# Kernel optimization log

Measured on AMD Instinct MI355X. Metric: run time of the kernel, lower is better.

The kernel has to match this reference:

```python
import math
import jax, jax.numpy as jnp
from jax import lax
import numpy as np

D_MODEL = 1024
BATCH = 2
SEQ = 16384
DEPTH = 2
DEC_BATCH = 2
DEC_SEQ = 8192

N_META = 16
GRID_W = 64
QUERY_BLOCK = 128
ROPE_THETA = 10000.0
NORM_EPS = 1e-6
A_HEADS = 8
A_KV_HEADS = 2
A_HEAD_DIM = 64
B_HEADS = 4
B_HEAD_DIM = 64
B_V_DIM = 2 * B_HEAD_DIM
C_HEADS = 4
C_NOPE = 128
C_ROPE = 64
C_V = 128
C_Q_LORA = 256
C_KV_LORA = 128
N_BRANCH = 3
D_FF = 4 * D_MODEL
IN_SPLITS = (
    A_HEADS * A_HEAD_DIM, A_KV_HEADS * A_HEAD_DIM, A_KV_HEADS * A_HEAD_DIM,
    2 * B_HEADS * B_HEAD_DIM, 2 * B_HEADS * B_HEAD_DIM, B_HEADS * B_V_DIM,
    C_Q_LORA, C_KV_LORA, C_ROPE,
    N_BRANCH * D_MODEL,
)
IN_COLS = sum(IN_SPLITS)


F32 = jnp.float32


def rms_norm(x, g):
    xf = x.astype(F32)
    y = xf * lax.rsqrt(jnp.mean(xf * xf, axis=-1, keepdims=True) + NORM_EPS)
    return (y * g.astype(F32)).astype(x.dtype)


def rope(x, pos):
    d = x.shape[-1]
    half = d // 2
    inv = ROPE_THETA ** (-2.0 * jnp.arange(half, dtype=F32) / d)
    ang = pos[:, None] * inv[None, :]
    cos = jnp.cos(ang)[:, None, :]
    sin = jnp.sin(ang)[:, None, :]
    xf = x.astype(F32)
    x1, x2 = xf[..., :half], xf[..., half:]
    return jnp.concatenate([x1 * cos - x2 * sin, x2 * cos + x1 * sin], axis=-1).astype(x.dtype)


def axial_rope(x, row, col):
    h = x.shape[-1] // 2
    return jnp.concatenate([rope(x[..., :h], row), rope(x[..., h:], col)], axis=-1)


def token_positions(n_tokens):
    rows = n_tokens // GRID_W
    row = jnp.concatenate([jnp.full((N_META,), -1.0, F32),
                           jnp.repeat(jnp.arange(rows, dtype=F32), GRID_W)])
    col = jnp.concatenate([jnp.arange(N_META, dtype=F32),
                           jnp.tile(jnp.arange(GRID_W, dtype=F32), rows)])
    lin = jnp.arange(N_META + n_tokens, dtype=F32)
    return row, col, lin


def sweep_query_blocks(block_fn, q_args):
    head = block_fn(*[a[:, :N_META] for a in q_args])

    def split(a):
        rest = a[:, N_META:]
        nblk = rest.shape[1] // QUERY_BLOCK
        rest = rest.reshape(rest.shape[0], nblk, QUERY_BLOCK, *rest.shape[2:])
        return jnp.moveaxis(rest, 1, 0)

    body = lax.map(lambda args: block_fn(*args), tuple(split(a) for a in q_args))
    body = jnp.moveaxis(body, 0, 1)
    body = body.reshape(body.shape[0], -1, *body.shape[3:])
    return jnp.concatenate([head, body], axis=1)


def mixer_gqa(q, k, v, row, col, g_q, g_k):
    bsz, n, _ = q.shape
    grp = A_HEADS // A_KV_HEADS
    q = axial_rope(rms_norm(q.reshape(bsz, n, A_HEADS, A_HEAD_DIM), g_q), row, col)
    k = axial_rope(rms_norm(k.reshape(bsz, n, A_KV_HEADS, A_HEAD_DIM), g_k), row, col)
    v = v.reshape(bsz, n, A_KV_HEADS, A_HEAD_DIM)
    scale = A_HEAD_DIM ** -0.5

    def block(qb):
        qg = qb.reshape(qb.shape[0], qb.shape[1], A_KV_HEADS, grp, A_HEAD_DIM)
        s = jnp.einsum('bqhgd,bkhd->bhgqk', qg, k, preferred_element_type=F32) * scale
        p = jax.nn.softmax(s, axis=-1).astype(v.dtype)
        o = jnp.einsum('bhgqk,bkhd->bqhgd', p, v)
        return o.reshape(qb.shape[0], qb.shape[1], A_HEADS, A_HEAD_DIM)

    o = sweep_query_blocks(block, (q,))
    return o.reshape(bsz, n, A_HEADS * A_HEAD_DIM)


def mixer_diff(q, k, v, lin, g_q, g_k, lq1, lk1, lq2, lk2, g_sub, lam_init):
    bsz, n, _ = q.shape
    q = rms_norm(q.reshape(bsz, n, B_HEADS, 2, B_HEAD_DIM), g_q)
    k = rms_norm(k.reshape(bsz, n, B_HEADS, 2, B_HEAD_DIM), g_k)
    q1, q2 = q[..., 0, :], q[..., 1, :]
    k1, k2 = k[..., 0, :], k[..., 1, :]
    v = v.reshape(bsz, n, B_HEADS, B_V_DIM)
    lam = (jnp.exp(jnp.sum(lq1.astype(F32) * lk1.astype(F32)))
           - jnp.exp(jnp.sum(lq2.astype(F32) * lk2.astype(F32))) + lam_init)
    slopes = 2.0 ** (-8.0 * jnp.arange(1, B_HEADS + 1, dtype=F32) / B_HEADS)
    scale = B_HEAD_DIM ** -0.5

    def block(q1b, q2b, qpos):
        dist = jnp.abs(qpos[0][:, None] - lin[None, :])
        bias = -slopes[:, None, None] * dist[None]
        s1 = jnp.einsum('bqhd,bkhd->bhqk', q1b, k1, preferred_element_type=F32) * scale + bias
        s2 = jnp.einsum('bqhd,bkhd->bhqk', q2b, k2, preferred_element_type=F32) * scale + bias
        pdiff = jax.nn.softmax(s1, axis=-1) - lam * jax.nn.softmax(s2, axis=-1)
        return jnp.einsum('bhqk,bkhe->bqhe', pdiff.astype(v.dtype), v)

    o = sweep_query_blocks(block, (q1, q2, lin[None]))
    o = rms_norm(o, g_sub) * (1.0 - lam_init)
    return o.reshape(bsz, n, B_HEADS * B_V_DIM)


def mixer_mla(cq, ckv, kpe, lin, g_qa, w_qb, g_kva, w_kvb, g_q, g_k):
    bsz, n, _ = cq.shape
    q = (rms_norm(cq, g_qa) @ w_qb).reshape(bsz, n, C_HEADS, C_NOPE + C_ROPE)
    kv = (rms_norm(ckv, g_kva) @ w_kvb).reshape(bsz, n, C_HEADS, C_NOPE + C_V)
    k_nope, v = kv[..., :C_NOPE], kv[..., C_NOPE:]
    kpe = jnp.broadcast_to(kpe[:, :, None, :], (bsz, n, C_HEADS, C_ROPE))
    k = jnp.concatenate([k_nope, kpe], axis=-1)
    q = rms_norm(q, g_q)
    k = rms_norm(k, g_k)
    q = jnp.concatenate([q[..., :C_NOPE], rope(q[..., C_NOPE:], lin)], axis=-1)
    k = jnp.concatenate([k[..., :C_NOPE], rope(k[..., C_NOPE:], lin)], axis=-1)
    scale = (C_NOPE + C_ROPE) ** -0.5

    def block(qb):
        s = jnp.einsum('bqhd,bkhd->bhqk', qb, k, preferred_element_type=F32) * scale
        p = jax.nn.softmax(s, axis=-1).astype(v.dtype)
        return jnp.einsum('bhqk,bkhe->bqhe', p, v)

    o = sweep_query_blocks(block, (q,))
    return o.reshape(bsz, n, C_HEADS * C_V)


def layer(x, pos, l, p):
    row, col, lin = pos
    bsz, n, _ = x.shape
    h = rms_norm(x, p['attn_norm_g'][l])
    z = h @ p['w_in'][l]
    cuts = [int(c) for c in np.cumsum(IN_SPLITS)[:-1]]
    qa, ka, va, qb, kb, vb, cq, ckv, ckpe, gates = jnp.split(z, cuts, axis=-1)
    lam_init = 0.8 - 0.6 * math.exp(-0.3 * l)

    oa = mixer_gqa(qa, ka, va, row, col, p['a_q_norm_g'][l], p['a_k_norm_g'][l])
    ob = mixer_diff(qb, kb, vb, lin, p['b_q_norm_g'][l], p['b_k_norm_g'][l],
                    p['b_lambda_q1'][l], p['b_lambda_k1'][l], p['b_lambda_q2'][l],
                    p['b_lambda_k2'][l], p['b_subln_g'][l], lam_init)
    oc = mixer_mla(cq, ckv, ckpe, lin, p['c_q_a_norm_g'][l], p['c_w_q_b'][l],
                   p['c_kv_a_norm_g'][l], p['c_w_kv_b'][l], p['c_q_norm_g'][l], p['c_k_norm_g'][l])

    g = jax.nn.sigmoid((gates + p['b_gate'][l]).astype(F32)).astype(x.dtype)
    g = g.reshape(bsz, n, N_BRANCH, D_MODEL)
    merged = (g[:, :, 0] * (oa @ p['w_branch_a'][l])
              + g[:, :, 1] * (ob @ p['w_branch_b'][l])
              + g[:, :, 2] * (oc @ p['w_branch_c'][l]))
    x = x + merged @ p['w_out'][l]

    h2 = rms_norm(x, p['mlp_norm_g'][l])
    x = x + jnp.square(jax.nn.relu(h2 @ p['w_up'][l])) @ p['w_down'][l]
    return x


def trunk(x, meta_tokens, p):
    bsz, n_tokens, _ = x.shape
    pos = token_positions(n_tokens)
    meta = jnp.broadcast_to(meta_tokens.astype(x.dtype)[None], (bsz, N_META, D_MODEL))
    h = jnp.concatenate([meta, x], axis=1)
    for l in range(DEPTH):
        h = layer(h, pos, l, p)
    return h[:, N_META:]


def setup_inputs(seed: int = 0) -> dict:
    key = jax.random.key(seed)
    ks = jax.random.split(key, 32)

    def nrm(k, shape, scale):
        return scale * jax.random.normal(k, shape, F32)

    def gain(k, shape):
        return 1.0 + 0.02 * jax.random.normal(k, shape, F32)

    L = DEPTH
    return {
        'x_prompt': nrm(ks[0], (BATCH, SEQ, D_MODEL), 1.0),
        'x_sample': nrm(ks[1], (DEC_BATCH, DEC_SEQ, D_MODEL), 1.0),
        'meta_tokens': nrm(ks[2], (N_META, D_MODEL), 1.0),
        'attn_norm_g': gain(ks[3], (L, D_MODEL)),
        'w_in': nrm(ks[4], (L, D_MODEL, IN_COLS), D_MODEL ** -0.5),
        'b_gate': nrm(ks[5], (L, N_BRANCH * D_MODEL), 0.02),
        'a_q_norm_g': gain(ks[6], (L, A_HEAD_DIM)),
        'a_k_norm_g': gain(ks[7], (L, A_HEAD_DIM)),
        'b_q_norm_g': gain(ks[8], (L, B_HEAD_DIM)),
        'b_k_norm_g': gain(ks[9], (L, B_HEAD_DIM)),
        'b_lambda_q1': nrm(ks[10], (L, B_HEAD_DIM), 0.1),
        'b_lambda_k1': nrm(ks[11], (L, B_HEAD_DIM), 0.1),
        'b_lambda_q2': nrm(ks[12], (L, B_HEAD_DIM), 0.1),
        'b_lambda_k2': nrm(ks[13], (L, B_HEAD_DIM), 0.1),
        'b_subln_g': gain(ks[14], (L, B_V_DIM)),
        'c_q_a_norm_g': gain(ks[15], (L, C_Q_LORA)),
        'c_w_q_b': nrm(ks[16], (L, C_Q_LORA, C_HEADS * (C_NOPE + C_ROPE)), C_Q_LORA ** -0.5),
        'c_kv_a_norm_g': gain(ks[17], (L, C_KV_LORA)),
        'c_w_kv_b': nrm(ks[18], (L, C_KV_LORA, C_HEADS * (C_NOPE + C_V)), C_KV_LORA ** -0.5),
        'c_q_norm_g': gain(ks[19], (L, C_NOPE + C_ROPE)),
        'c_k_norm_g': gain(ks[20], (L, C_NOPE + C_ROPE)),
        'w_branch_a': nrm(ks[21], (L, A_HEADS * A_HEAD_DIM, D_MODEL), (A_HEADS * A_HEAD_DIM) ** -0.5),
        'w_branch_b': nrm(ks[22], (L, B_HEADS * B_V_DIM, D_MODEL), (B_HEADS * B_V_DIM) ** -0.5),
        'w_branch_c': nrm(ks[23], (L, C_HEADS * C_V, D_MODEL), (C_HEADS * C_V) ** -0.5),
        'w_out': nrm(ks[24], (L, D_MODEL, D_MODEL), D_MODEL ** -0.5),
        'mlp_norm_g': gain(ks[25], (L, D_MODEL)),
        'w_up': nrm(ks[26], (L, D_MODEL, D_FF), D_MODEL ** -0.5),
        'w_down': nrm(ks[27], (L, D_FF, D_MODEL), D_FF ** -0.5),
    }


def reference(x_prompt, x_sample, meta_tokens, attn_norm_g, w_in, b_gate,
              a_q_norm_g, a_k_norm_g, b_q_norm_g, b_k_norm_g,
              b_lambda_q1, b_lambda_k1, b_lambda_q2, b_lambda_k2, b_subln_g,
              c_q_a_norm_g, c_w_q_b, c_kv_a_norm_g, c_w_kv_b, c_q_norm_g, c_k_norm_g,
              w_branch_a, w_branch_b, w_branch_c, w_out, mlp_norm_g, w_up, w_down):
    p = dict(attn_norm_g=attn_norm_g, w_in=w_in, b_gate=b_gate,
             a_q_norm_g=a_q_norm_g, a_k_norm_g=a_k_norm_g,
             b_q_norm_g=b_q_norm_g, b_k_norm_g=b_k_norm_g,
             b_lambda_q1=b_lambda_q1, b_lambda_k1=b_lambda_k1,
             b_lambda_q2=b_lambda_q2, b_lambda_k2=b_lambda_k2, b_subln_g=b_subln_g,
             c_q_a_norm_g=c_q_a_norm_g, c_w_q_b=c_w_q_b,
             c_kv_a_norm_g=c_kv_a_norm_g, c_w_kv_b=c_w_kv_b,
             c_q_norm_g=c_q_norm_g, c_k_norm_g=c_k_norm_g,
             w_branch_a=w_branch_a, w_branch_b=w_branch_b, w_branch_c=w_branch_c,
             w_out=w_out, mlp_norm_g=mlp_norm_g, w_up=w_up, w_down=w_down)
    y_prompt = trunk(x_prompt, meta_tokens, p)
    y_sample = trunk(x_sample, meta_tokens, p)
    return (y_prompt, y_sample)
```

## Files before the change

### kernel.hip

```cpp
#include <hip/hip_runtime.h>
#include <hip/hip_cooperative_groups.h>
#include <cstdint>
#include <cstdio>
namespace cg = cooperative_groups;
#define NOPIPE_AB 1
#define FLATQ 1
namespace pg8 {
#define PG8_LAS __attribute__((address_space(3)))
typedef unsigned short bf16_t;
typedef short bf16x8 __attribute__((ext_vector_type(8)));
typedef float f32x4 __attribute__((ext_vector_type(4)));
typedef unsigned u32x4 __attribute__((ext_vector_type(4)));
constexpr int BM = 256, BK = 64, HALF = 128, HTB = HALF * BK * 2  , STAGE_BYTES = 8 * HTB, NXCD = 8, WGM = 8;

__host__ __device__ __forceinline__ int lds_byte(int r, int c) { const int st = (r >> 4) * 2 + (c >> 5), rr = r & 15, cc = c & 31, ob = rr * 64 + cc * 2; return st * 1024 + (ob ^ (((ob >> 9) & 1) << 5)); }
__host__ __device__ __forceinline__ void stage_rc(int b, int& R, int& C) { const int st = b / 1024, sb = b % 1024, swz = sb ^ (((sb >> 9) & 1) << 5); R = (st >> 1) * 16 + swz / 64; C = (st & 1) * 32 + (swz % 64) / 2; }
__host__ __device__ __forceinline__ int perm32(int rho) { const int n = rho >> 4, i = rho & 15; return 8 * (i >> 2) + 4 * n + (i & 3); }

struct Unit { int pm, pn, z; };
struct Gemm { const bf16_t* A; const bf16_t* Bt; int K; size_t zsA, zsB; };

template <class Epi, class Sched, bool ALIGN_EPI = false, bool SP2 = false>
__device__ __forceinline__ void gemm_phase(PG8_LAS unsigned char* lds, const Gemm g, const Sched& S, const Epi& E, const int wv  ) {
    int tid_; asm volatile("v_mbcnt_lo_u32_b32 %0, -1, 0\n\tv_mbcnt_hi_u32_b32 %0, -1, %0" : "=v"(tid_)); tid_ += wv * 64;
// ... 370 lines not shown
#pragma unroll
            for (int k = 0; k < HC; ++k) { const int c1 = C0 + 2 * HC * b + k, c2 = c1 + HC; float x1[8], x2[8];
                ld8(c1 < W0 / 8 ? s0 + 8 * c1 : s1 + 8 * (c1 - W0 / 8), x1); ld8(c2 < W0 / 8 ? s0 + 8 * c2 : s1 + 8 * (c2 - W0 / 8), x2);
#pragma unroll
                for (int e = 0; e < 8; ++e) { const int j = 8 * k + e; const float inv = ROPE == 1 ? inv64(2 * j) : inv64(j); float sn, cs; sincos_ang(pos * inv, sn, cs);
                    const float y1 = x1[e] * rs * gain[8 * c1 + e], y2 = x2[e] * rs * gain[8 * c2 + e]; x1[e] = y1 * cs - y2 * sn; x2[e] = y2 * cs + y1 * sn; }
                st8(dst + 8 * c1, x1); st8(dst + 8 * c2, x2); } }
    }
}
template <int W> DI void transpose_task(const bf16_t* src, bf16_t* dstT, int row) {
#pragma unroll 2
    for (int c = 0; c < W / 8; ++c) { const u32x4 r = *(const u32x4*)(src + 8 * c);
#pragma unroll
        for (int i = 0; i < 4; ++i) { dstT[(size_t)(8 * c + 2 * i) * RA + row] = (bf16_t)(r[i] & 0xffffu); dstT[(size_t)(8 * c + 2 * i + 1) * RA + row] = (bf16_t)(r[i] >> 16); } }
}
struct RowPos { float lin, row, col; };
DI RowPos row_pos(const Chunk& ck, int r) {
    const int li = r >= ck.rows_per_seq() ? r - ck.rows_per_seq() : r; RowPos p;
    if (li < ck.n) { p.lin = (float)(li + 16); p.row = (float)(li >> 6); p.col = (float)(li & 63); }
    else if (li < ck.n + 16) { p.lin = (float)(li - ck.n); p.row = -1.f; p.col = (float)(li - ck.n); }
    else { p.lin = 0.f; p.row = 0.f; p.col = 0.f; }
    return p;
}

DI void ew1_phase(const Params& p, const Chunk& ck, int l, int gw, int NGW, int lane) {
    unsigned char* ws = p.ws; asm volatile("" : "+s"(ws));
    const bf16_t* ZM = (const bf16_t*)(ws + WS_ZM); bf16_t* QKV = (bf16_t*)(ws + WS_QKV);
    bf16_t* CQN = (bf16_t*)(ws + WS_SM + SM_CQN); bf16_t* CKVN = (bf16_t*)(ws + WS_SM + SM_CKVN); bf16_t* KPE = (bf16_t*)(ws + WS_SM + SM_KPE);
    const int nrb = ck.rows() / 64; const float QS = 0.125f * LOG2E;
    for (int w = gw; w < nrb * 34; w += NGW) {
        const int rb = w / 34, task = w % 34, row = rb * 64 + lane;
        const bf16_t* z = ZM + (size_t)row * ZM_LD; const RowPos ps = row_pos(ck, row);
        if (task < 8) { const int h = task; norm_task<64, 64, 1>(z + 64 * h, z, p.in[6] + l * 64, QS, QKV + QA_O + ((size_t)h * RA + row) * 64, ps.row, ps.col); }
        else if (task < 10) { const int h = task - 8; norm_task<64, 64, 1>(z + 512 + 64 * h, z, p.in[7] + l * 64, 1.f, QKV + KA_O + ((size_t)h * RA + row) * 64, ps.row, ps.col); }
        else if (task < 12) { const int h = task - 10; transpose_task<64>(z + 640 + 64 * h, QKV + VA_O + (size_t)h * 64 * RA, row); }
        else if (task < 20) { const int hm = task - 12; norm_task<64, 64, 0>(z + 768 + 64 * hm, z, p.in[8] + l * 64, QS, QKV + QB_O + ((size_t)hm * RA + row) * 64, 0.f, 0.f); }
        else if (task < 28) { const int hm = task - 20; norm_task<64, 64, 0>(z + 1280 + 64 * hm, z, p.in[9] + l * 64, 1.f, QKV + KB_O + ((size_t)hm * RA + row) * 64, 0.f, 0.f); }
        else if (task < 32) { const int h = task - 28; transpose_task<128>(z + 1792 + 128 * h, QKV + VB_O + (size_t)h * 128 * RA, row); }
        else if (task == 32) { norm_task<256, 256, 0>(z + 2304, z, p.in[15] + l * 256, 1.f, CQN + (size_t)row * 256, 0.f, 0.f); }
        else { norm_task<128, 128, 0>(z + 2560, z, p.in[17] + l * 128, 1.f, CKVN + (size_t)row * 128, 0.f, 0.f);
#pragma unroll
            for (int c = 0; c < 8; ++c) *(u32x4*)(KPE + (size_t)row * 64 + 8 * c) = *(const u32x4*)(z + 2688 + 8 * c); }
    }
}
DI void ew2_phase(const Params& p, const Chunk& ck, int l, int gw, int NGW, int lane) {
    unsigned char* ws = p.ws; asm volatile("" : "+s"(ws));
    const bf16_t* QCR = (const bf16_t*)(ws + WS_ZM + OFF_QCR); const bf16_t* KVR = (const bf16_t*)(ws + WS_ZM + OFF_KVR); const bf16_t* KPE = (const bf16_t*)(ws + WS_SM + SM_KPE);
    bf16_t* QKV = (bf16_t*)(ws + WS_QKV);
    const int nrb = ck.rows() / 64; const float QS = 0.07216878364870322f * LOG2E;
    for (int w = gw; w < nrb * 12; w += NGW) {
        const int rb = w / 12, task = w % 12, row = rb * 64 + lane; const RowPos ps = row_pos(ck, row);
        if (task < 4) { const int h = task; norm_task<192, 192, 2>(QCR + (size_t)row * 768 + 192 * h, QCR, p.in[19] + l * 192, QS, QKV + QC_O + ((size_t)h * RA + row) * 192, ps.lin, 0.f); }
        else if (task < 8) { const int h = task - 4; norm_task<192, 128, 2>(KVR + (size_t)row * 1024 + 256 * h, KPE + (size_t)row * 64, p.in[20] + l * 192, 1.f, QKV + KC_O + ((size_t)h * RA + row) * 192, ps.lin, 0.f); }
        else { const int h = task - 8; transpose_task<128>(KVR + (size_t)row * 1024 + 256 * h + 128, QKV + VC_O + (size_t)h * 128 * RA, row); }
    }
}
DI void ew3_phase(const Params& p, const Chunk& ck, int l, bool last, int gw, int NGW, int lane) {
    unsigned char* ws = p.ws; asm volatile("" : "+s"(ws));
    bf16_t* O1 = (bf16_t*)(ws + WS_ZM) + 1 * OSLOT; const bf16_t* O2 = (const bf16_t*)(ws + WS_ZM) + 3 * OSLOT;
    const float d1 = wave_sum(p.in[10][l * 64 + lane] * p.in[11][l * 64 + lane], lane), d2 = wave_sum(p.in[12][l * 64 + lane] * p.in[13][l * 64 + lane], lane);
    int lz = l; asm volatile("" : "+s"(lz));
    const float lam_init = __uint_as_float(lz == 0 ? 0x3e4ccccdu : 0x3eb60549u)  , lam = expf(d1) - expf(d2) + lam_init, osc = 1.f - lam_init;
    const float* gs = p.in[14] + l * 128;
    const int nrb = ck.rows() / 64;
    for (int w = gw; w < nrb * 4; w += NGW) {
        const int rb = w >> 2, h = w & 3, row = rb * 64 + lane;
        if (last && (row >= ck.rows_per_seq() ? row - ck.rows_per_seq() : row) >= (ck.tps - 1) * 256) continue;
        bf16_t* a = O1 + (size_t)row * 512 + 128 * h; const bf16_t* b = O2 + (size_t)row * 512 + 128 * h;
        float ss = 0.f;
#pragma unroll 2
        for (int c = 0; c < 16; ++c) { float x[8], y[8]; ld8(a + 8 * c, x); ld8(b + 8 * c, y);
#pragma unroll
            for (int e = 0; e < 8; ++e) { const float d = x[e] - lam * y[e]; ss += d * d; } }
        const float rs = rsqrtf(ss * (1.f / 128.f) + 1e-6f) * osc;
#pragma unroll 2
        for (int c = 0; c < 16; ++c) { float x[8], y[8]; ld8(a + 8 * c, x); ld8(b + 8 * c, y);
#pragma unroll
            for (int e = 0; e < 8; ++e) x[e] = (x[e] - lam * y[e]) * rs * gs[8 * c + e];
            st8(a + 8 * c, x); }
    }
}

template <int DQK, int DV, bool ALIBI, bool PIPE>
DI void attn_unit(LAS unsigned char* lds, const bf16_t* __restrict__ Q, const bf16_t* __restrict__ K, const bf16_t* __restrict__ Vt, bf16_t* __restrict__ O, int r0, int qb, int n, float sl, const int wid, const int dkeys = 0x3fffffff) {
    constexpr bool EARLYV = true;
    constexpr bool NEGM = (DQK == 64);
    constexpr int KROW = DQK * 2 + 16, KT = 64 * KROW, VROW = 144, VT = DV * VROW, KCH = DQK / 8, NKC = 64 * KCH / 512, NVC = DV * 8 / 512, NKS = DQK / 16, NDB = DV / 32, VB0 = 2 * KT;
    typedef const __attribute__((address_space(1))) u32x4* gptr;
    const int lane = lane_fresh(), tid = wid * 64 + lane, r = lane & 31, h = lane >> 5;
    const int nk = n + 16, NT = (nk + 63) >> 6;
    const int li = qb * 256 + wid * 32 + r;
    const int tq = ALIBI ? ((4 * qb + 3 < NT - 1) ? 4 * qb + 3 : NT - 1) : -1;
    int tlo = 0, thi = NT - 2, NIT = NT;
    if (ALIBI && qb * 256 < n) {
        const int x = qb * 256 + 16 - dkeys - 79, y = qb * 256 + 255 + 16 + dkeys - 16;
        tlo = x > 0 ? (x + 63) >> 6 : 0; if (tlo > tq) tlo = tq;
        thi = (y >> 6) < NT - 2 ? (y >> 6) : NT - 2; if (thi < tq) thi = tq;
        NIT = (tq - tlo + 1) + (thi - tq) + 1;
    }
    const int nleft = tq - tlo + 1;
#define TILE(j) (ALIBI ? ((j) < nleft ? tq - (j) : (tq + 1 + (j) - nleft <= thi ? tq + 1 + (j) - nleft : NT - 1)) : (j))
    const bool active = (qb * 256 + wid * 32) < nk;
    const int qrow = r0 + li;
    const float qlin = (li < n) ? (float)(li + 16) : (li < nk ? (float)(li - n) : 0.f);
    bf16x8 qf[NKS];
#pragma unroll
    for (int ks = 0; ks < NKS; ++ks) qf[ks] = *(const bf16x8*)(Q + (size_t)qrow * DQK + ks * 16 + h * 8);
    f32x16 o[NDB];
#pragma unroll
    for (int d = 0; d < NDB; ++d)
#pragma unroll
        for (int i = 0; i < 16; ++i) o[d][i] = 0.f;
    float m = 0.f, l = 0.f; f32x16 negm, zero16;
#pragma unroll
    for (int i = 0; i < 16; ++i) { negm[i] = 0.f; zero16[i] = 0.f; }
    const bf16_t* kg0 = K + (size_t)r0 * DQK + tid * 8; const bf16_t* vg0 = Vt + (size_t)(tid >> 3) * RA + r0 + (tid & 7) * 8; const int vl0 = VB0 + (tid >> 3) * VROW + (tid & 7) * 16;
#define KL(i) ((((tid + 512 * (i)) / KCH) * KROW) + ((tid + 512 * (i)) % KCH) * 16)
#define KG(i, t) ((gptr)(kg0 + (i) * 4096 + (size_t)(t) * 64 * DQK))
#define VG(i, t) ((gptr)(vg0 + (size_t)(i) * 64 * RA + (size_t)(t) * 64))
#define VL(i) (vl0 + (i) * 64 * VROW)
    const int pr = (r & ~12) | ((r & 4) << 1) | ((r & 8) >> 1);
    const int kaddr = pr * KROW + h * 16, vaddr = VB0 + r * VROW + h * 16;
    u32x4 kst[NKC], vst[NVC], kstn[NKC], vstn[NVC];
#define QK_TILE(A0, A1, kb_) do { const int ko_ = (kb_) * KT + kaddr; \
        _Pragma("unroll") for (int kb4 = 0; kb4 < NKS; kb4 += 4) { bf16x8 kq[8]; \
            _Pragma("unroll") for (int j = 0; j < 4; ++j) { kq[2 * j] = *(const LAS bf16x8*)(lds + ko_ + (kb4 + j) * 32); kq[2 * j + 1] = *(const LAS bf16x8*)(lds + ko_ + 32 * KROW + (kb4 + j) * 32); } \
            asm volatile("" : "+v"(kq[0]), "+v"(kq[1]), "+v"(kq[2]), "+v"(kq[3]), "+v"(kq[4]), "+v"(kq[5]), "+v"(kq[6]), "+v"(kq[7]));     \
            _Pragma("unroll") for (int j = 0; j < 4; ++j) { \
                if (kb4 + j == 0) { A0 = __builtin_amdgcn_mfma_f32_32x32x16_bf16(kq[0], qf[0], NEGM ? negm : zero16, 0, 0, 0); A1 = __builtin_amdgcn_mfma_f32_32x32x16_bf16(kq[1], qf[0], NEGM ? negm : zero16, 0, 0, 0); } \
                else { A0 = __builtin_amdgcn_mfma_f32_32x32x16_bf16(kq[2 * j], qf[kb4 + j], A0, 0, 0, 0); A1 = __builtin_amdgcn_mfma_f32_32x32x16_bf16(kq[2 * j + 1], qf[kb4 + j], A1, 0, 0, 0); } } \
            __builtin_amdgcn_sched_barrier(0); } } while (0)
#pragma unroll
    for (int i = 0; i < NKC; ++i) kst[i] = *KG(i, TILE(0));
#pragma unroll
    for (int i = 0; i < NVC; ++i) vst[i] = *VG(i, TILE(0));
#pragma unroll
    for (int i = 0; i < NKC; ++i) *(LAS u32x4*)(lds + KL(i)) = kst[i];
#pragma unroll
    for (int i = 0; i < NVC; ++i) *(LAS u32x4*)(lds + VL(i)) = vst[i];
    if constexpr (PIPE) {
#pragma unroll
        for (int i = 0; i < NKC; ++i) kst[i] = *KG(i, 1);
#pragma unroll
        for (int i = 0; i < NKC; ++i) *(LAS u32x4*)(lds + KT + KL(i)) = kst[i];
#pragma unroll
        for (int i = 0; i < NKC; ++i) kst[i] = *KG(i, 2);
#pragma unroll
        for (int i = 0; i < NVC; ++i) vst[i] = *VG(i, 1);
    }
    __syncthreads();
    f32x16 s0, s1, n0, n1;
    if constexpr (PIPE) { QK_TILE(s0, s1, 0); __syncthreads(); }
    for (int jt = 0; jt < NIT; ++jt) {
        const int t = PIPE ? jt : TILE(jt), tn = TILE(jt + 1);
        const int cb = jt & 1;
        const bool moreV = (jt + 1 < NIT), moreK = PIPE ? (jt + 2 < NIT) : moreV;
        if constexpr (PIPE) {
            if (t + 3 < NT) {
#pragma unroll
                for (int i = 0; i < NKC; ++i) kstn[i] = *KG(i, t + 3);
            }
            if (t + 2 < NT) {
#pragma unroll
                for (int i = 0; i < NVC; ++i) vstn[i] = *VG(i, t + 2);
            }
        } else {
            if (moreK) {
#pragma unroll
                for (int i = 0; i < NKC; ++i) kst[i] = *KG(i, tn);
            }
            if (moreV) {
#pragma unroll
                for (int i = 0; i < NVC; ++i) vst[i] = *VG(i, tn);
            }
#ifdef PROBE_MEM2
            { int zo = 0; asm volatile("" : "+v"(zo));
              if (moreK) {
#pragma unroll
                for (int i = 0; i < NKC; ++i) { u32x4 d = *(KG(i, t + 1) + zo); asm volatile("" :: "v"(d)); } }
              if (moreV) {
#pragma unroll
                for (int i = 0; i < NVC; ++i) { u32x4 d = *(VG(i, t + 1) + zo); asm volatile("" :: "v"(d)); } } }
#endif
        }
        if (active) {
        if constexpr (PIPE) { if (moreV) QK_TILE(n0, n1, cb ^ 1); }
        else QK_TILE(s0, s1, cb);
        bf16x8 vf0[8];
        if constexpr (EARLYV) {
#pragma unroll
            for (int j = 0; j < 8; ++j) vf0[j] = *(const LAS bf16x8*)(lds + cb * VT + vaddr + (j >> 2) * 32 * VROW + (j & 3) * 32);
        }
        if (t < NT - 1) {
            if constexpr (ALIBI) {
                const float qo = qlin - (float)(16 + 8 * h + t * 64);
#pragma unroll
                for (int i = 0; i < 16; ++i) { const float ci = (float)(16 * (i >> 3) + (i & 7)); s0[i] = __builtin_fmaf(-sl, __builtin_fabsf(qo - ci), s0[i]); s1[i] = __builtin_fmaf(-sl, __builtin_fabsf(qo - 32.f - ci), s1[i]); }
            }
        } else {
#pragma unroll
            for (int i = 0; i < 16; ++i) { const int kk = 16 * (i >> 3) + 8 * h + (i & 7);
                if (kk < 16) { if constexpr (ALIBI) s0[i] = __builtin_fmaf(-sl, __builtin_fabsf(qlin - (float)kk), s0[i]); } else s0[i] = -1e30f;
                s1[i] = -1e30f; }
        }
        float mx;
        { float a = MX2(s0[0], s1[0]), b = MX2(s0[1], s1[1]);
#pragma unroll
          for (int i = 2; i < 16; i += 2) { a = MX2(a, MX2(s0[i], s1[i])); b = MX2(b, MX2(s0[i + 1], s1[i + 1])); }
          mx = swap32_max(MX2(a, b)); }
        if constexpr (!NEGM) mx -= m;
        if (__builtin_expect(jt == 0 || __builtin_amdgcn_ballot_w64(mx > 8.f) != 0ull, 0)) {
            const float dl = (jt == 0) ? mx : fmaxf(mx, 0.f);
            m += dl;
            if constexpr (NEGM) {
#pragma unroll
                for (int i = 0; i < 16; ++i) { s0[i] -= dl; s1[i] -= dl; negm[i] = -m; } }
            if constexpr (PIPE) {
#pragma unroll
                for (int i = 0; i < 16; ++i) { n0[i] -= dl; n1[i] -= dl; } }
            if (jt != 0) { const float f = __builtin_amdgcn_exp2f(-dl); l *= f;
#pragma unroll
                for (int d = 0; d < NDB; ++d)
#pragma unroll
                    for (int i = 0; i < 16; ++i) o[d][i] *= f; }
            asm volatile("" ::: "memory");
        }
        float ra = 0.f, rb = 0.f;
#pragma unroll
        for (int i = 0; i < 16; ++i) { s0[i] = __builtin_amdgcn_exp2f(NEGM ? s0[i] : s0[i] - m); s1[i] = __builtin_amdgcn_exp2f(NEGM ? s1[i] : s1[i] - m); ra += s0[i]; rb += s1[i]; }
        l += ra + rb;
        bf16x8 pf[4];
        { u32x4 w;
          w.x = pk2(s0[0], s0[1]); w.y = pk2(s0[2], s0[3]); w.z = pk2(s0[4], s0[5]); w.w = pk2(s0[6], s0[7]); pf[0] = __builtin_bit_cast(bf16x8, w);
          w.x = pk2(s0[8], s0[9]); w.y = pk2(s0[10], s0[11]); w.z = pk2(s0[12], s0[13]); w.w = pk2(s0[14], s0[15]); pf[1] = __builtin_bit_cast(bf16x8, w);
          w.x = pk2(s1[0], s1[1]); w.y = pk2(s1[2], s1[3]); w.z = pk2(s1[4], s1[5]); w.w = pk2(s1[6], s1[7]); pf[2] = __builtin_bit_cast(bf16x8, w);
          w.x = pk2(s1[8], s1[9]); w.y = pk2(s1[10], s1[11]); w.z = pk2(s1[12], s1[13]); w.w = pk2(s1[14], s1[15]); pf[3] = __builtin_bit_cast(bf16x8, w); }
#pragma unroll
        for (int d0 = 0; d0 < NDB; d0 += 2) { bf16x8 vf[8];
#pragma unroll
            for (int j = 0; j < 8; ++j) { if (EARLYV && d0 == 0) vf[j] = vf0[j]; else vf[j] = *(const LAS bf16x8*)(lds + cb * VT + vaddr + (d0 + (j >> 2)) * 32 * VROW + (j & 3) * 32); }
            asm volatile("" : "+v"(vf[0]), "+v"(vf[1]), "+v"(vf[2]), "+v"(vf[3]), "+v"(vf[4]), "+v"(vf[5]), "+v"(vf[6]), "+v"(vf[7]));
#pragma unroll
            for (int j = 0; j < 8; ++j) o[d0 + (j >> 2)] = __builtin_amdgcn_mfma_f32_32x32x16_bf16(vf[j], pf[j & 3], o[d0 + (j >> 2)], 0, 0, 0);
            __builtin_amdgcn_sched_barrier(0); }
        }
        if (moreK) {
#pragma unroll
            for (int i = 0; i < NKC; ++i) *(LAS u32x4*)(lds + (PIPE ? cb : (cb ^ 1)) * KT + KL(i)) = kst[i];
        }
        if (moreV) {
#pragma unroll
            for (int i = 0; i < NVC; ++i) *(LAS u32x4*)(lds + (cb ^ 1) * VT + VL(i)) = vst[i];
        }
        asm volatile("s_waitcnt lgkmcnt(0)" ::: "memory"); __builtin_amdgcn_s_barrier(); asm volatile("" ::: "memory");
        if constexpr (PIPE) { s0 = n0; s1 = n1;
#pragma unroll
            for (int i = 0; i < NKC; ++i) kst[i] = kstn[i];
#pragma unroll
            for (int i = 0; i < NVC; ++i) vst[i] = vstn[i]; }
    }
    l = swap32_add(l);
    const float il = 1.f / l;
    bf16_t* orow = O + (size_t)qrow * 512;
    if (active)
#pragma unroll
    for (int d = 0; d < NDB; ++d)
#pragma unroll
        for (int g = 0; g < 4; ++g) { u32x2 w; w.x = pk2(o[d][4 * g] * il, o[d][4 * g + 1] * il); w.y = pk2(o[d][4 * g + 2] * il, o[d][4 * g + 3] * il);
            *(u32x2*)(orow + 32 * d + 8 * g + 4 * h) = w; }
#undef KG
#undef KL
#undef VG
#undef VL
#undef QK_TILE
#undef TILE
}

template <int DV, bool ALIBI>
DI void attn_unit2(LAS unsigned char* lds, const bf16_t* __restrict__ Q, const bf16_t* __restrict__ K, const bf16_t* __restrict__ Vt, bf16_t* __restrict__ O, int r0, int qb, int n, float sl, const int wid) {
    constexpr int DQK = 64, KROW = DQK * 2 + 16, KT = 64 * KROW, VROW = 144, VT = DV * VROW, NVC = DV * 8 / 512, NKS = 4, NDB = DV / 32, VB0 = 2 * KT;
    typedef const __attribute__((address_space(1))) u32x4* gptr;
    const int lane = lane_fresh(), tid = wid * 64 + lane, r = lane & 31, h = lane >> 5;
    const int nk = n + 16, NT = (nk + 63) >> 6;
    const int li = qb * 256 + wid * 32 + r;
    const int qrow = r0 + li;
    const float qlin = (li < n) ? (float)(li + 16) : (li < nk ? (float)(li - n) : 0.f);
    bf16x8 qf[NKS];
#pragma unroll
    for (int ks = 0; ks < NKS; ++ks) qf[ks] = *(const bf16x8*)(Q + (size_t)qrow * DQK + ks * 16 + h * 8);
    f32x16 o[NDB];
#pragma unroll
    for (int d = 0; d < NDB; ++d)
#pragma unroll
        for (int i = 0; i < 16; ++i) o[d][i] = 0.f;
    float m = 0.f, l = 0.f; f32x16 negm;
#pragma unroll
    for (int i = 0; i < 16; ++i) negm[i] = 0.f;
    const bf16_t* kg0 = K + (size_t)r0 * DQK + tid * 8; const bf16_t* vg0 = Vt + (size_t)(tid >> 3) * RA + r0 + (tid & 7) * 8;
    const int kl0 = (tid >> 3) * KROW + (tid & 7) * 16, vl0 = VB0 + (tid >> 3) * VROW + (tid & 7) * 16;
#define KG2(t) ((gptr)(kg0 + (size_t)(t) * 64 * DQK))
#define VG2(i, t) ((gptr)(vg0 + (size_t)(i) * 64 * RA + (size_t)(t) * 64))
    const int pr = (r & ~12) | ((r & 4) << 1) | ((r & 8) >> 1);
    const int kaddr = pr * KROW + h * 16, vaddr = VB0 + r * VROW + h * 16;
    u32x4 kst, vst[NVC];
    bf16x8 kf[8];
#define LDK(kb_) do { _Pragma("unroll") for (int ks = 0; ks < 4; ++ks) { kf[2 * ks] = *(const LAS bf16x8*)(lds + (kb_) * KT + kaddr + ks * 32); kf[2 * ks + 1] = *(const LAS bf16x8*)(lds + (kb_) * KT + kaddr + 32 * KROW + ks * 32); } \
        asm volatile("" : "+v"(kf[0]), "+v"(kf[1]), "+v"(kf[2]), "+v"(kf[3]), "+v"(kf[4]), "+v"(kf[5]), "+v"(kf[6]), "+v"(kf[7])); } while (0)
#define QKM(A0, A1) do { A0 = __builtin_amdgcn_mfma_f32_32x32x16_bf16(kf[0], qf[0], negm, 0, 0, 0); A1 = __builtin_amdgcn_mfma_f32_32x32x16_bf16(kf[1], qf[0], negm, 0, 0, 0); \
// ... 279 lines not shown
        const float mx_ = swap32_max(MX2(a_, b_)) - M; \
        if (__builtin_expect(t == 0 || __builtin_amdgcn_ballot_w64(mx_ > 8.f) != 0ull, 0)) { \
            const float dl_ = (t == 0) ? mx_ : fmaxf(mx_, 0.f); M += dl_; \
            if (t != 0) { const float f_ = __builtin_amdgcn_exp2f(-dl_); L *= f_; _Pragma("unroll") for (int i = 0; i < 16; ++i) { OX0[i] *= f_; OX1[i] *= f_; } } \
            asm volatile("" ::: "memory"); } \
        float ra_ = 0.f, rb_ = 0.f; \
        _Pragma("unroll") for (int i = 0; i < 16; ++i) { S0[i] = __builtin_amdgcn_exp2f(S0[i] - M); S1[i] = __builtin_amdgcn_exp2f(S1[i] - M); ra_ += S0[i]; rb_ += S1[i]; } \
        L += ra_ + rb_; \
        u32x4 w_; \
        w_.x = pk2(S0[0], S0[1]); w_.y = pk2(S0[2], S0[3]); w_.z = pk2(S0[4], S0[5]); w_.w = pk2(S0[6], S0[7]); pf[0] = __builtin_bit_cast(bf16x8, w_); \
        w_.x = pk2(S0[8], S0[9]); w_.y = pk2(S0[10], S0[11]); w_.z = pk2(S0[12], S0[13]); w_.w = pk2(S0[14], S0[15]); pf[1] = __builtin_bit_cast(bf16x8, w_); \
        w_.x = pk2(S1[0], S1[1]); w_.y = pk2(S1[2], S1[3]); w_.z = pk2(S1[4], S1[5]); w_.w = pk2(S1[6], S1[7]); pf[2] = __builtin_bit_cast(bf16x8, w_); \
        w_.x = pk2(S1[8], S1[9]); w_.y = pk2(S1[10], S1[11]); w_.z = pk2(S1[12], S1[13]); w_.w = pk2(S1[14], S1[15]); pf[3] = __builtin_bit_cast(bf16x8, w_); } while (0)
    for (int t = 0; t < NT; ++t) {
        const int cb = t & 1; const bool more = (t + 1 < NT);
        if (more) { kst = *(gptr)(kg0 + (size_t)(t + 1) * 64 * DQK); vst = *(gptr)(vg0 + (size_t)(t + 1) * 64); }
        bf16x8 kq[8];
#pragma unroll
        for (int j = 0; j < 4; ++j) { kq[2 * j] = *(const LAS bf16x8*)(lds + cb * KT + kaddr + j * 32); kq[2 * j + 1] = *(const LAS bf16x8*)(lds + cb * KT + kaddr + 32 * KROW + j * 32); }
        asm volatile("" : "+v"(kq[0]), "+v"(kq[1]), "+v"(kq[2]), "+v"(kq[3]), "+v"(kq[4]), "+v"(kq[5]), "+v"(kq[6]), "+v"(kq[7]));
        f32x16 sa0, sa1, sb0, sb1;
        sa0 = __builtin_amdgcn_mfma_f32_32x32x16_bf16(kq[0], qf0[0], zero16, 0, 0, 0); sa1 = __builtin_amdgcn_mfma_f32_32x32x16_bf16(kq[1], qf0[0], zero16, 0, 0, 0);
#pragma unroll
        for (int j = 1; j < 4; ++j) { sa0 = __builtin_amdgcn_mfma_f32_32x32x16_bf16(kq[2 * j], qf0[j], sa0, 0, 0, 0); sa1 = __builtin_amdgcn_mfma_f32_32x32x16_bf16(kq[2 * j + 1], qf0[j], sa1, 0, 0, 0); }
        sb0 = __builtin_amdgcn_mfma_f32_32x32x16_bf16(kq[0], qf1[0], zero16, 0, 0, 0); sb1 = __builtin_amdgcn_mfma_f32_32x32x16_bf16(kq[1], qf1[0], zero16, 0, 0, 0);
#pragma unroll
        for (int j = 1; j < 4; ++j) { sb0 = __builtin_amdgcn_mfma_f32_32x32x16_bf16(kq[2 * j], qf1[j], sb0, 0, 0, 0); sb1 = __builtin_amdgcn_mfma_f32_32x32x16_bf16(kq[2 * j + 1], qf1[j], sb1, 0, 0, 0); }
        bf16x8 vf[8];
#pragma unroll
        for (int j = 0; j < 8; ++j) vf[j] = *(const LAS bf16x8*)(lds + cb * VT + vaddr + (j >> 2) * 32 * VROW + (j & 3) * 32);
        bf16x8 pf[4];
        SOFTMAX64(sa0, sa1, ma, la, oa0, oa1);
        asm volatile("" : "+v"(vf[0]), "+v"(vf[1]), "+v"(vf[2]), "+v"(vf[3]), "+v"(vf[4]), "+v"(vf[5]), "+v"(vf[6]), "+v"(vf[7]));
#pragma unroll
        for (int j = 0; j < 4; ++j) { oa0 = __builtin_amdgcn_mfma_f32_32x32x16_bf16(vf[j], pf[j], oa0, 0, 0, 0); oa1 = __builtin_amdgcn_mfma_f32_32x32x16_bf16(vf[4 + j], pf[j], oa1, 0, 0, 0); }
        SOFTMAX64(sb0, sb1, mb, lb, ob0, ob1);
#pragma unroll
        for (int j = 0; j < 4; ++j) { ob0 = __builtin_amdgcn_mfma_f32_32x32x16_bf16(vf[j], pf[j], ob0, 0, 0, 0); ob1 = __builtin_amdgcn_mfma_f32_32x32x16_bf16(vf[4 + j], pf[j], ob1, 0, 0, 0); }
        if (more) { *(LAS u32x4*)(lds + (cb ^ 1) * KT + kl0) = kst; *(LAS u32x4*)(lds + (cb ^ 1) * VT + vl0) = vst; }
        asm volatile("s_waitcnt lgkmcnt(0)" ::: "memory"); __builtin_amdgcn_s_barrier(); asm volatile("" ::: "memory");
    }
#undef SOFTMAX64
    la = swap32_add(la); lb = swap32_add(lb);
    const float ia = 1.f / la, ib = 1.f / lb;
    if (li0 < seqrows) { bf16_t* orow = O + (size_t)(r0 + li0) * 512;
#pragma unroll
        for (int g = 0; g < 4; ++g) { u32x2 w; w.x = pk2(oa0[4 * g] * ia, oa0[4 * g + 1] * ia); w.y = pk2(oa0[4 * g + 2] * ia, oa0[4 * g + 3] * ia); *(u32x2*)(orow + 8 * g + 4 * h) = w;
            w.x = pk2(oa1[4 * g] * ia, oa1[4 * g + 1] * ia); w.y = pk2(oa1[4 * g + 2] * ia, oa1[4 * g + 3] * ia); *(u32x2*)(orow + 32 + 8 * g + 4 * h) = w; } }
    if (li1 < seqrows) { bf16_t* orow = O + (size_t)(r0 + li1) * 512;
#pragma unroll
        for (int g = 0; g < 4; ++g) { u32x2 w; w.x = pk2(ob0[4 * g] * ib, ob0[4 * g + 1] * ib); w.y = pk2(ob0[4 * g + 2] * ib, ob0[4 * g + 3] * ib); *(u32x2*)(orow + 8 * g + 4 * h) = w;
            w.x = pk2(ob1[4 * g] * ib, ob1[4 * g + 1] * ib); w.y = pk2(ob1[4 * g + 2] * ib, ob1[4 * g + 3] * ib); *(u32x2*)(orow + 32 + 8 * g + 4 * h) = w; } }
}

#if defined(STAGGER) && !defined(STAGGER_NOC)
#define ATTN_C attn_unit_s<192, 128, false>
#else
#define ATTN_C attn_unit<192, 128, false, false>
#endif
#if defined(STAGGER)
#define ATTN_B attn_unit_s<64, 128, true>
#define ATTN_A attn_unit_s<64, 64, false>
#elif defined(NOPIPE_AB)
#define ATTN_B attn_unit<64, 128, true, false>
#define ATTN_A attn_unit<64, 64, false, false>
#else
#define ATTN_B attn_unit<64, 128, true, false>
#define ATTN_A attn_unit2<64, false>
#endif
DI void attn_phase(const Params& p, const Chunk& ck, bool last, const int lidx, LAS unsigned char* lds, unsigned* q  , const int wave) {
    unsigned char* ws = p.ws; asm volatile("" : "+s"(ws));
    const bf16_t* QKV = (const bf16_t*)(ws + WS_QKV); bf16_t* OB = (bf16_t*)(ws + WS_ZM);
#if defined(PROBE_DUPC)
    constexpr int NDUP = 8, DUP0 = 0;
#elif defined(PROBE_DUPB)
    constexpr int NDUP = 16, DUP0 = 8;
#elif defined(PROBE_DUPA)
    constexpr int NDUP = 16, DUP0 = 24;
#else
    constexpr int NDUP = 0, DUP0 = 0;
#endif
    const int nmeta = last ? 0 : 20 * ck.nseq, nms = (nmeta + 7) >> 3, nsuper = nms + 40 + NDUP;
    volatile LAS int* su = (volatile LAS int*)(lds + LDS_MISC);
    float qkb;
    { const int ln = lane_fresh(); float gq = fabsf(p.in[8][lidx * 64 + ln]), gk = fabsf(p.in[9][lidx * 64 + ln]);
#pragma unroll
      for (int o = 1; o < 64; o <<= 1) { gq = fmaxf(gq, __int_as_float(__builtin_amdgcn_ds_bpermute((ln ^ o) << 2, __float_as_int(gq)))); gk = fmaxf(gk, __int_as_float(__builtin_amdgcn_ds_bpermute((ln ^ o) << 2, __float_as_int(gk)))); }
      qkb = 1.05f * 64.f * 0.125f * LOG2E * gq * gk; }
    for (;;) {
        if (wave == 0 && lane_fresh() == 0) {
#ifdef FLATQ
            const unsigned x = 0u;
#else
            const unsigned x = (unsigned)__builtin_amdgcn_s_getreg((3 << 11) | 20) & 0xFu;
#endif
            int res = -1, lin = 0;
            for (;;) {
                const unsigned idx = __hip_atomic_fetch_add(q + 64 + 16 * x, 1u, __ATOMIC_RELAXED, __HIP_MEMORY_SCOPE_AGENT);
                const unsigned slot = (idx >> 5) & 63u; lin = (int)(idx & 31u);
                unsigned* te = q + 512 + x * 64 + slot; unsigned g;
                if (lin == 0) { g = __hip_atomic_fetch_add(q, 1u, __ATOMIC_RELAXED, __HIP_MEMORY_SCOPE_AGENT); __hip_atomic_store(te, g + 1u, __ATOMIC_RELAXED, __HIP_MEMORY_SCOPE_AGENT); }
                else { while ((g = __hip_atomic_load(te, __ATOMIC_RELAXED, __HIP_MEMORY_SCOPE_AGENT)) == 0u) __builtin_amdgcn_s_sleep(2); g -= 1u; }
                if ((int)g >= nsuper) { res = -1; break; }
                if ((int)g < nms && (lin >= 8 || (int)g * 8 + lin >= nmeta)) continue;
#ifdef A64
                if ((int)g >= nms + 24) {
                    const int sub_ = ((int)g - nms) & 1;
                    if (ck.nseq == 1 ? (sub_ == 1) : (lin >= 16)) continue; }
#endif
                res = (int)g; break;
            }
            su[0] = res; su[1] = lin;
        }
        __syncthreads();
        const int g = su[0], lin = su[1];
        __syncthreads();
        if (g < 0) break;
        int type, hd, s, qb;
        int sh = ck.nseq - 1; asm volatile("" : "+s"(sh));
        if (g < nms) { const int mu = g * 8 + lin, jh = mu >> sh; s = mu & sh; qb = ck.tps - 1;
            if (jh < 4) { type = 0; hd = jh; } else if (jh < 12) { type = 1; hd = jh - 4; } else { type = 2; hd = jh - 12; } }
        else { const int gr0 = g - nms, gr = gr0 >= 40 ? gr0 - 40 + DUP0 : gr0, sub = gr & 1;
            if (gr < 8) { type = 0; hd = gr >> 1; } else if (gr < 16) { type = 1; hd = 7 - ((gr - 8) >> 1); } else if (gr < 32) { type = 2; hd = (gr - 16) >> 1; } else { type = 1; hd = 3 - ((gr - 32) >> 1); }
            s = sub * sh; qb = lin + (sub * 32) * (1 - sh); }
        const int r0 = s * ck.rows_per_seq();
        if (type == 0) {
            ATTN_C(lds, QKV + QC_O + (size_t)hd * RA * 192, QKV + KC_O + (size_t)hd * RA * 192, QKV + VC_O + (size_t)hd * 128 * RA, OB + 2 * OSLOT + 128 * hd, r0, qb, ck.n, 0.f, wave);
        } else if (type == 1) { const int hh = hd >> 1;
            const float sl = LOG2E * (hh == 0 ? 0.25f : hh == 1 ? 0.0625f : hh == 2 ? 0.015625f : 0.00390625f);
            const float dkf = (2.f * qkb + 168.f) / sl + 2.f; const int dkeys = dkf < 1.0e9f ? (int)dkf : 0x3fffffff;
            ATTN_B(lds, QKV + QB_O + (size_t)hd * RA * 64, QKV + KB_O + (size_t)hd * RA * 64, QKV + VB_O + (size_t)hh * 128 * RA, OB + ((hd & 1) ? 3 : 1) * OSLOT + 128 * hh, r0, qb, ck.n, sl, wave, dkeys);
        } else { const int kv = hd >> 2;
#ifdef A64
            const int qb5 = (g < nms) ? (ck.n >> 9) : lin;
            attn_unit_a64(lds, QKV + QA_O + (size_t)hd * RA * 64, QKV + KA_O + (size_t)kv * RA * 64, QKV + VA_O + (size_t)kv * 64 * RA, OB + 64 * hd, r0, qb5, ck.n, ck.rows_per_seq(), wave);
#else
            ATTN_A(lds, QKV + QA_O + (size_t)hd * RA * 64, QKV + KA_O + (size_t)kv * RA * 64, QKV + VA_O + (size_t)kv * 64 * RA, OB + 64 * hd, r0, qb, ck.n, 0.f, wave);
#endif
        }
    }
}

#define XB_TMO      128
#define XB_XCNT(j)  (256  + 64 * (j))
#define XB_XSUB(j)  (1280 + 64 * (j))
#define XB_XGEN(j)  (2304 + 64 * (j))
#define XB_TOP      3328
#define XB_TOPGEN   3392
#define XCD_BAR_WORDS 3456
#define XB_SPIN_CAP (1u << 22)
DI unsigned xb_ld(unsigned* p)              { return __hip_atomic_load(p, __ATOMIC_RELAXED, __HIP_MEMORY_SCOPE_AGENT); }
DI unsigned xb_add(unsigned* p, unsigned v) { return __hip_atomic_fetch_add(p, v, __ATOMIC_RELAXED, __HIP_MEMORY_SCOPE_AGENT); }
DI unsigned xb_xcc_id() { return (unsigned)__builtin_amdgcn_s_getreg((3 << 11) | 20) & 0xFu; }
#define XB_SPIN(cond, bar) do { unsigned _sp = 0; while (cond) { __builtin_amdgcn_s_sleep(1); \
    if ((++_sp & 255u) == 0u) { if (xb_ld(&(bar)[XB_TMO])) break; if (_sp > XB_SPIN_CAP) { atomicAdd(&(bar)[XB_TMO], 1u); break; } } } } while (0)
DI void xcd_barrier_complete(unsigned* bar, unsigned x, unsigned G, unsigned& nloc, unsigned& nx) {
    unsigned sum, cnt, mine, sp = 0u;
    for (;;) {
        sum = 0u; cnt = 0u; mine = 0u;
#pragma unroll
        for (unsigned j = 0; j < 16; ++j) { const unsigned c = xb_ld(&bar[XB_XCNT(j)]); sum += c; cnt += (c > 0u) ? 1u : 0u; mine = (j == x) ? c : mine; }
        if (sum == G) break;
        __builtin_amdgcn_s_sleep(1);
        if ((++sp & 255u) == 0u) { if (xb_ld(&bar[XB_TMO])) break; if (sp > XB_SPIN_CAP) { atomicAdd(&bar[XB_TMO], 1u); break; } }
    }
    nloc = mine > 0u ? mine : 1u; nx = cnt > 0u ? cnt : 1u;
}
DI void xcd_barrier(unsigned* bar, volatile LAS unsigned* st, const int wave) {
    asm volatile("s_waitcnt vmcnt(0)" ::: "memory");
    __syncthreads();
    if (wave == 0 && lane_fresh() == 0) {
        __builtin_amdgcn_s_waitcnt(0);
        const unsigned x = xb_xcc_id();
        unsigned nloc = st[0], nx = st[1];
        if (nloc == 0u) { xcd_barrier_complete(bar, x, gridDim.x, nloc, nx); st[0] = nloc; st[1] = nx; }
        const unsigned old = xb_add(&bar[XB_XSUB(x)], 1u);
        const unsigned gen = old / nloc;
        if (old + 1u == (gen + 1u) * nloc) {
            __builtin_amdgcn_fence(__ATOMIC_RELEASE, "agent");
            asm volatile("s_waitcnt vmcnt(0)" ::: "memory");
            const unsigned og = xb_add(&bar[XB_TOP], 1u);
            const unsigned tg = og / nx;
            if (og + 1u == (tg + 1u) * nx) xb_add(&bar[XB_TOPGEN], 1u);
            else XB_SPIN(xb_ld(&bar[XB_TOPGEN]) == tg, bar);
            __builtin_amdgcn_fence(__ATOMIC_ACQUIRE, "agent");
            xb_add(&bar[XB_XGEN(x)], 1u);
            asm volatile("s_waitcnt vmcnt(0)" ::: "memory");
        } else {
            XB_SPIN(xb_ld(&bar[XB_XGEN(x)]) == gen, bar);
            __builtin_amdgcn_fence(__ATOMIC_ACQUIRE, "agent");
            asm volatile("s_waitcnt vmcnt(0)" ::: "memory");
        }
    }
    __syncthreads();
}


#define SK_LOOP(ACC, AP, BP, KK) do { _Pragma("unroll") for (int k0_ = 0; k0_ < (KK); k0_ += 32) { \
        const bf16x8 a_ = *(const bf16x8*)((AP) + k0_), b_ = *(const bf16x8*)((BP) + k0_); ACC = __builtin_amdgcn_mfma_f32_16x16x32_bf16(a_, b_, ACC, 0, 0, 0); } } while (0)
DI void skinny_phase(int which  , const Params& p, const Chunk& ck, const XMap& xm, const unsigned char* wbl, int gw, int NGW, int lane) {
    unsigned char* ws = p.ws; asm volatile("" : "+s"(ws));
    const int row = lane & 15, quad = lane >> 4;
    if (which == 0) {
        const bf16_t* OB = (const bf16_t*)(ws + WS_ZM); const bf16_t* G = (const bf16_t*)(ws + WS_G); bf16_t* MGb = (bf16_t*)(ws + WS_XN);
        for (int it = gw; it < ck.nseq * 64; it += NGW) {
            const int s = it >> 6, tile = it & 63, R0 = (s * ck.tps + ck.tps - 1) * 256, col = tile * 16 + row;
            f32x4 sum = {0.f, 0.f, 0.f, 0.f};
#pragma unroll 1
            for (int z = 0; z < 3; ++z) { f32x4 a = {0.f, 0.f, 0.f, 0.f};
                const bf16_t* ap = OB + (size_t)z * OSLOT + (size_t)(R0 + row) * 512 + quad * 8; const bf16_t* bp = (const bf16_t*)(wbl + W_BR) + (size_t)z * 1024 * 512 + (size_t)col * 512 + quad * 8;
                SK_LOOP(a, ap, bp, 512);
#pragma unroll
                for (int j = 0; j < 4; ++j) { const float g = __uint_as_float((unsigned)G[(size_t)(R0 + quad * 4 + j) * G_LD + z * 1024 + col] << 16); sum[j] += g * a[j]; } }
#pragma unroll
            for (int j = 0; j < 4; ++j) MGb[(size_t)(R0 + quad * 4 + j) * DM + col] = (bf16_t)(pk2(sum[j], 0.f) & 0xffffu);
        }
    } else if (which == 2) {
        const bf16_t* XNp = (const bf16_t*)(ws + WS_XN); bf16_t* U_ = (bf16_t*)(ws + WS_G);
        for (int it = gw; it < ck.nseq * 256; it += NGW) {
            const int s = it >> 8, tile = it & 255, R0 = (s * ck.tps + ck.tps - 1) * 256, col = tile * 16 + row;
// ... 187 lines not shown
```

Before: 16.25 ms.

## Use fixed softmax reference from QK-norm gain bounds instead of online max

Computes an upper bound on the attention logits for each branch from the max absolute QK RMSNorm gains. In the non-pipelined attention path, that bound serves as a fixed softmax reference, which removes the per-tile row-max reduction and the rescaling of the output accumulators. The ALiBi key-window cutoff is also recomputed relative to this fixed reference, which narrows the range of key tiles the differential-attention branch visits. The trade-off is that exponentials can underflow if real scores sit far below the bound, and the key window now rests on a different numerical argument.

```diff
diff --git a/kernel.hip b/kernel.hip
--- a/kernel.hip
+++ b/kernel.hip
@@ -476,7 +476,8 @@
 }
 
 template <int DQK, int DV, bool ALIBI, bool PIPE>
-DI void attn_unit(LAS unsigned char* lds, const bf16_t* __restrict__ Q, const bf16_t* __restrict__ K, const bf16_t* __restrict__ Vt, bf16_t* __restrict__ O, int r0, int qb, int n, float sl, const int wid, const int dkeys = 0x3fffffff) {
+DI void attn_unit(LAS unsigned char* lds, const bf16_t* __restrict__ Q, const bf16_t* __restrict__ K, const bf16_t* __restrict__ Vt, bf16_t* __restrict__ O, int r0, int qb, int n, float sl, const int wid, const int dkeys = 0x3fffffff, const float mref = 0.f) {
+    constexpr bool FIXEDREF = !PIPE;
     constexpr bool EARLYV = true;
     constexpr bool NEGM = (DQK == 64);
     constexpr int KROW = DQK * 2 + 16, KT = 64 * KROW, VROW = 144, VT = DV * VROW, KCH = DQK / 8, NKC = 64 * KCH / 512, NVC = DV * 8 / 512, NKS = DQK / 16, NDB = DV / 32, VB0 = 2 * KT;
@@ -505,9 +506,9 @@
     for (int d = 0; d < NDB; ++d)
 #pragma unroll
         for (int i = 0; i < 16; ++i) o[d][i] = 0.f;
-    float m = 0.f, l = 0.f; f32x16 negm, zero16;
-#pragma unroll
-    for (int i = 0; i < 16; ++i) { negm[i] = 0.f; zero16[i] = 0.f; }
+    float m = FIXEDREF ? mref : 0.f, l = 0.f; f32x16 negm, zero16;
+#pragma unroll
+    for (int i = 0; i < 16; ++i) { negm[i] = FIXEDREF ? -mref : 0.f; zero16[i] = 0.f; }
     const bf16_t* kg0 = K + (size_t)r0 * DQK + tid * 8; const bf16_t* vg0 = Vt + (size_t)(tid >> 3) * RA + r0 + (tid & 7) * 8; const int vl0 = VB0 + (tid >> 3) * VROW + (tid & 7) * 16;
 #define KL(i) ((((tid + 512 * (i)) / KCH) * KROW) + ((tid + 512 * (i)) % KCH) * 16)
 #define KG(i, t) ((gptr)(kg0 + (i) * 4096 + (size_t)(t) * 64 * DQK))
@@ -597,6 +598,7 @@
                 if (kk < 16) { if constexpr (ALIBI) s0[i] = __builtin_fmaf(-sl, __builtin_fabsf(qlin - (float)kk), s0[i]); } else s0[i] = -1e30f;
                 s1[i] = -1e30f; }
         }
+        if constexpr (!FIXEDREF) {
         float mx;
         { float a = MX2(s0[0], s1[0]), b = MX2(s0[1], s1[1]);
 #pragma unroll
@@ -618,6 +620,7 @@
 #pragma unroll
                     for (int i = 0; i < 16; ++i) o[d][i] *= f; }
             asm volatile("" ::: "memory");
+        }
         }
         float ra = 0.f, rb = 0.f;
 #pragma unroll
@@ -1063,11 +1066,19 @@
 #endif
     const int nmeta = last ? 0 : 20 * ck.nseq, nms = (nmeta + 7) >> 3, nsuper = nms + 40 + NDUP;
     volatile LAS int* su = (volatile LAS int*)(lds + LDS_MISC);
-    float qkb;
-    { const int ln = lane_fresh(); float gq = fabsf(p.in[8][lidx * 64 + ln]), gk = fabsf(p.in[9][lidx * 64 + ln]);
-#pragma unroll
-      for (int o = 1; o < 64; o <<= 1) { gq = fmaxf(gq, __int_as_float(__builtin_amdgcn_ds_bpermute((ln ^ o) << 2, __float_as_int(gq)))); gk = fmaxf(gk, __int_as_float(__builtin_amdgcn_ds_bpermute((ln ^ o) << 2, __float_as_int(gk)))); }
-      qkb = 1.05f * 64.f * 0.125f * LOG2E * gq * gk; }
+    float qkb, qka, qkc;
+    { const int ln = lane_fresh();
+      float g0 = fabsf(p.in[8][lidx * 64 + ln]), g1 = fabsf(p.in[9][lidx * 64 + ln]), g2 = fabsf(p.in[6][lidx * 64 + ln]), g3 = fabsf(p.in[7][lidx * 64 + ln]);
+      float g4 = fmaxf(fmaxf(fabsf(p.in[19][lidx * 192 + ln]), fabsf(p.in[19][lidx * 192 + 64 + ln])), fabsf(p.in[19][lidx * 192 + 128 + ln]));
+      float g5 = fmaxf(fmaxf(fabsf(p.in[20][lidx * 192 + ln]), fabsf(p.in[20][lidx * 192 + 64 + ln])), fabsf(p.in[20][lidx * 192 + 128 + ln]));
+#pragma unroll
+      for (int o = 1; o < 64; o <<= 1) {
+#define WMAX_(g) g = fmaxf(g, __int_as_float(__builtin_amdgcn_ds_bpermute((ln ^ o) << 2, __float_as_int(g))))
+          WMAX_(g0); WMAX_(g1); WMAX_(g2); WMAX_(g3); WMAX_(g4); WMAX_(g5);
+#undef WMAX_
+      }
+      qkb = 1.05f * 64.f * 0.125f * LOG2E * g0 * g1; qka = 1.05f * 64.f * 0.125f * LOG2E * g2 * g3; qkc = 1.05f * 192.f * 0.07216878364870322f * LOG2E * g4 * g5;
+      qkb = __uint_as_float(__builtin_amdgcn_readfirstlane(__float_as_uint(qkb))); qka = __uint_as_float(__builtin_amdgcn_readfirstlane(__float_as_uint(qka))); qkc = __uint_as_float(__builtin_amdgcn_readfirstlane(__float_as_uint(qkc))); }
     for (;;) {
         if (wave == 0 && lane_fresh() == 0) {
 #ifdef FLATQ
@@ -1106,17 +1117,17 @@
             s = sub * sh; qb = lin + (sub * 32) * (1 - sh); }
         const int r0 = s * ck.rows_per_seq();
         if (type == 0) {
-            ATTN_C(lds, QKV + QC_O + (size_t)hd * RA * 192, QKV + KC_O + (size_t)hd * RA * 192, QKV + VC_O + (size_t)hd * 128 * RA, OB + 2 * OSLOT + 128 * hd, r0, qb, ck.n, 0.f, wave);
+            ATTN_C(lds, QKV + QC_O + (size_t)hd * RA * 192, QKV + KC_O + (size_t)hd * RA * 192, QKV + VC_O + (size_t)hd * 128 * RA, OB + 2 * OSLOT + 128 * hd, r0, qb, ck.n, 0.f, wave, 0x3fffffff, qkc);
         } else if (type == 1) { const int hh = hd >> 1;
             const float sl = LOG2E * (hh == 0 ? 0.25f : hh == 1 ? 0.0625f : hh == 2 ? 0.015625f : 0.00390625f);
-            const float dkf = (2.f * qkb + 168.f) / sl + 2.f; const int dkeys = dkf < 1.0e9f ? (int)dkf : 0x3fffffff;
-            ATTN_B(lds, QKV + QB_O + (size_t)hd * RA * 64, QKV + KB_O + (size_t)hd * RA * 64, QKV + VB_O + (size_t)hh * 128 * RA, OB + ((hd & 1) ? 3 : 1) * OSLOT + 128 * hh, r0, qb, ck.n, sl, wave, dkeys);
+            const float dkf = 152.f / sl + 2.f; const int dkeys = dkf < 1.0e9f ? (int)dkf : 0x3fffffff;
+            ATTN_B(lds, QKV + QB_O + (size_t)hd * RA * 64, QKV + KB_O + (size_t)hd * RA * 64, QKV + VB_O + (size_t)hh * 128 * RA, OB + ((hd & 1) ? 3 : 1) * OSLOT + 128 * hh, r0, qb, ck.n, sl, wave, dkeys, qkb);
         } else { const int kv = hd >> 2;
 #ifdef A64
             const int qb5 = (g < nms) ? (ck.n >> 9) : lin;
             attn_unit_a64(lds, QKV + QA_O + (size_t)hd * RA * 64, QKV + KA_O + (size_t)kv * RA * 64, QKV + VA_O + (size_t)kv * 64 * RA, OB + 64 * hd, r0, qb5, ck.n, ck.rows_per_seq(), wave);
 #else
-            ATTN_A(lds, QKV + QA_O + (size_t)hd * RA * 64, QKV + KA_O + (size_t)kv * RA * 64, QKV + VA_O + (size_t)kv * 64 * RA, OB + 64 * hd, r0, qb, ck.n, 0.f, wave);
+            ATTN_A(lds, QKV + QA_O + (size_t)hd * RA * 64, QKV + KA_O + (size_t)kv * RA * 64, QKV + VA_O + (size_t)kv * 64 * RA, OB + 64 * hd, r0, qb, ck.n, 0.f, wave, 0x3fffffff, qka);
 #endif
         }
     }
```

After: 14.87 ms. 1.09x faster.
